# Optimization experiments

Measured on AMD Instinct MI355X. Metric: run time of the kernel, lower is better.

## Reference

```python
import math
import jax, jax.numpy as jnp
from jax import lax

D_MODEL = 1024
BATCH = 4
SEQ = 8192
DEPTH = 4

GRID_W = 64
CTX_LEN = 256
N_EVEN = (DEPTH + 1) // 2
N_ODD = DEPTH // 2

D_CONV = 256
CONV_WIDTH = 3
RWKV_HEADS = 12
RWKV_HD = 64
D_RWKV = RWKV_HEADS * RWKV_HD
LORA_DECAY = 64
LORA_A = 64
LORA_G = 128
RWKV_COLS = 3 * D_RWKV + 2 * LORA_DECAY + 2 * LORA_A + LORA_G
D_IN_EVEN = 3 * D_CONV + RWKV_COLS
DECAY_SCALE = math.exp(-0.5)
GN_EPS = 64e-5
DIFF_HEADS = 6
DIFF_HD = 64
DIFF_VD = 2 * DIFF_HD
D_DIFF = DIFF_HEADS * DIFF_VD
AXIS_DIM = DIFF_HD // 2
ROPE_BASE = 10000.0
Q_BLOCK = 128
GMLP_GROUPS = 4
D_GMLP = 256
GMLP_GD = D_GMLP // GMLP_GROUPS
GMLP_CHUNK = 128
D_IN_ODD = 3 * D_DIFF + 2 * D_GMLP
N_EXPERTS = 16
EC_FACTOR = 2
D_EXPERT = 2048
ALPHA = (2.0 * DEPTH) ** 0.25
BETA = (8.0 * DEPTH) ** -0.25
LN_EPS = 1e-5
RMS_EPS = 1e-5


def layer_norm(x, g, b, eps=LN_EPS):
    xf = x.astype(jnp.float32)
    mu = jnp.mean(xf, axis=-1, keepdims=True)
    var = jnp.mean(jnp.square(xf - mu), axis=-1, keepdims=True)
    return ((xf - mu) * lax.rsqrt(var + eps)).astype(x.dtype) * g + b


def rms_norm(x, g):
    xf = x.astype(jnp.float32)
    return (xf * lax.rsqrt(jnp.mean(jnp.square(xf), axis=-1, keepdims=True) + RMS_EPS)).astype(x.dtype) * g


def shift_prev(u):
    return jnp.pad(u, ((0, 0), (1, 0), (0, 0)))[:, :-1]


def shift_next(u):
    return jnp.pad(u, ((0, 0), (0, 1), (0, 0)))[:, 1:]


def short_conv_mixer(p, conv_w):
    bg, cg, xin = jnp.split(p, 3, axis=-1)
    u = cg * xin
    return bg * (conv_w[0] * shift_prev(u) + conv_w[1] * u + conv_w[2] * shift_next(u))


def rwkv_features(p, shift_mu, decay_up, decay_0, a_up, a_0, g_up, k_xi, k_alpha):
    B, T, _ = p.shape
    H, K = RWKV_HEADS, RWKV_HD
    p = p + shift_mu * (0.5 * (shift_prev(p) + shift_next(p)) - p)
    r, k, v, dd, da, dg = jnp.split(
        p, [D_RWKV, 2 * D_RWKV, 3 * D_RWKV, 3 * D_RWKV + 2 * LORA_DECAY,
            3 * D_RWKV + 2 * LORA_DECAY + 2 * LORA_A], axis=-1)
    dd = dd.reshape(B, T, 2, LORA_DECAY)
    da = da.reshape(B, T, 2, LORA_A)
    w = jnp.exp(-DECAY_SCALE * jax.nn.sigmoid(decay_0 + jnp.einsum("btdr,drc->btdc", jnp.tanh(dd), decay_up)))
    a = jax.nn.sigmoid(a_0 + jnp.einsum("btdr,drc->btdc", da, a_up))
    g = jax.nn.sigmoid(dg) @ g_up
    kk = (k * k_xi).reshape(B, T, H, K)
    kk = kk * lax.rsqrt(jnp.sum(jnp.square(kk.astype(jnp.float32)), axis=-1, keepdims=True) + 1e-12).astype(kk.dtype)
    w = w.reshape(B, T, 2, H, K)
    a = a.reshape(B, T, 2, H, K)
    k_rep = k.reshape(B, T, 1, H, K) * (1.0 + (a - 1.0) * k_alpha.reshape(H, K))
    return (r.reshape(B, T, H, K), w, kk, a, k_rep, v.reshape(B, T, H, K), g)


def wkv_scan(s0, feats, d, reverse):
    r, w, kk, a, k_rep, v, _ = feats

    def step(s, inp):
        r_t, w_t, kk_t, a_t, k_t, v_t = inp
        sa = jnp.einsum("bhvk,bhk->bhv", s, kk_t)
        s = (s * w_t[:, :, None, :] - sa[..., None] * (kk_t * a_t)[:, :, None, :]
             + v_t[..., None] * k_t[:, :, None, :])
        return s, jnp.einsum("bhvk,bhk->bhv", s, r_t)

    xs = tuple(jnp.swapaxes(z, 0, 1).astype(jnp.float32)
               for z in (r, w[:, :, d], kk, a[:, :, d], k_rep[:, :, d], v))
    s_final, ys = lax.scan(step, s0, xs, reverse=reverse)
    return s_final, jnp.swapaxes(ys, 0, 1)


def rwkv_output(y, feats, r_bonus, gn_g, gn_b):
    r, _, _, _, k_rep, v, g = feats
    B, T = r.shape[:2]
    H, K = RWKV_HEADS, RWKV_HD
    yn = layer_norm(y.astype(r.dtype), gn_g.reshape(H, K), gn_b.reshape(H, K), eps=GN_EPS)
    bonus = jnp.sum(r * jnp.mean(k_rep, axis=2) * r_bonus.reshape(H, K), axis=-1, keepdims=True) * v
    return g * (yn + bonus).reshape(B, T, D_RWKV)


def rwkv_mixer(pc, px, shift_mu, decay_up, decay_0, a_up, a_0, g_up, k_xi, k_alpha,
               r_bonus, gn_g, gn_b, ctx_out):
    fc = rwkv_features(pc, shift_mu, decay_up, decay_0, a_up, a_0, g_up, k_xi, k_alpha)
    fx = rwkv_features(px, shift_mu, decay_up, decay_0, a_up, a_0, g_up, k_xi, k_alpha)
    B = px.shape[0]
    y_c, y_x = [], []
    for d, rev in ((0, False), (1, True)):
        s0 = jnp.zeros((B, RWKV_HEADS, RWKV_HD, RWKV_HD), jnp.float32)
        s_ctx, yc_d = wkv_scan(s0, fc, d, rev)
        _, yx_d = wkv_scan(s_ctx, fx, d, rev)
        y_c.append(yc_d)
        y_x.append(yx_d)
    out_x = rwkv_output(y_x[0] + y_x[1], fx, r_bonus, gn_g, gn_b)
    out_c = rwkv_output(y_c[0] + y_c[1], fc, r_bonus, gn_g, gn_b) if ctx_out else None
    return out_c, out_x


def even_mixer(hc, hx, w_in, w_out, conv_w, shift_mu, decay_up, decay_0, a_up, a_0, g_up,
               k_xi, k_alpha, r_bonus, gn_g, gn_b, ctx_out):
    px = hx @ w_in
    pc = hc @ (w_in if ctx_out else w_in[:, 3 * D_CONV:])
    rw_c_in = pc[..., 3 * D_CONV:] if ctx_out else pc
    rw_c, rw_x = rwkv_mixer(rw_c_in, px[..., 3 * D_CONV:], shift_mu, decay_up, decay_0, a_up, a_0,
                            g_up, k_xi, k_alpha, r_bonus, gn_g, gn_b, ctx_out)
    yx = jnp.concatenate([short_conv_mixer(px[..., :3 * D_CONV], conv_w), rw_x], axis=-1) @ w_out
    yc = None
    if ctx_out:
        yc = jnp.concatenate([short_conv_mixer(pc[..., :3 * D_CONV], conv_w), rw_c], axis=-1) @ w_out
    return yc, yx


def axial_rope_tables(T):
    rows = T // GRID_W
    row = jnp.repeat(jnp.arange(rows), GRID_W).astype(jnp.float32)
    col = jnp.tile(jnp.arange(GRID_W), rows).astype(jnp.float32)
    inv = ROPE_BASE ** (-jnp.arange(0, AXIS_DIM, 2, dtype=jnp.float32) / AXIS_DIM)
    ang_r = row[:, None] * inv
    ang_c = col[:, None] * inv
    return jnp.cos(ang_r), jnp.sin(ang_r), jnp.cos(ang_c), jnp.sin(ang_c)


def rotate(x, cos, sin):
    x1, x2 = jnp.split(x, 2, axis=-1)
    cos = cos[None, :, None, None, :].astype(x.dtype)
    sin = sin[None, :, None, None, :].astype(x.dtype)
    return jnp.concatenate([x1 * cos - x2 * sin, x1 * sin + x2 * cos], axis=-1)


def axial_rope(x, tables):
    cr, sr, cc, sc = tables
    return jnp.concatenate([rotate(x[..., :AXIS_DIM], cr, sr), rotate(x[..., AXIS_DIM:], cc, sc)], axis=-1)


def diff_attn(q, k, v, lam):
    s = jnp.einsum("bhmqd,bhmkd->bhmqk", q, k).astype(jnp.float32) * (DIFF_HD ** -0.5)
    p = jax.nn.softmax(s, axis=-1)
    pd = (p[:, :, 0] - lam * p[:, :, 1]).astype(v.dtype)
    return jnp.einsum("bhqk,bhkv->bhqv", pd, v)


def diff_attention_mixer(qc, kc, vc, qx, kx, vx, lam_q1, lam_k1, lam_q2, lam_k2, subln_g, lam_init):
    B, T, _ = qx.shape
    tables = axial_rope_tables(T)

    def split_qk(z):
        return z.reshape(B, z.shape[1], DIFF_HEADS, 2, DIFF_HD)

    def to_bhm(z):
        return jnp.transpose(z, (0, 2, 3, 1, 4))

    def v_heads(z):
        return jnp.transpose(z.reshape(B, z.shape[1], DIFF_HEADS, DIFF_VD), (0, 2, 1, 3))

    def head_norm(o):
        return (rms_norm(o, subln_g) * (1.0 - lam_init)).reshape(B, o.shape[1], D_DIFF)

    lam = (jnp.exp(jnp.sum(lam_q1 * lam_k1).astype(jnp.float32))
           - jnp.exp(jnp.sum(lam_q2 * lam_k2).astype(jnp.float32)) + lam_init)
    kc_h, vc_h = to_bhm(split_qk(kc)), v_heads(vc)
    qx_h = to_bhm(axial_rope(split_qk(qx), tables))
    k_all = jnp.concatenate([kc_h, to_bhm(axial_rope(split_qk(kx), tables))], axis=3)
    v_all = jnp.concatenate([vc_h, v_heads(vx)], axis=2)
    nb = T // Q_BLOCK
    q_blocks = jnp.moveaxis(qx_h.reshape(B, DIFF_HEADS, 2, nb, Q_BLOCK, DIFF_HD), 3, 0)
    o_blocks = lax.map(lambda qb: diff_attn(qb, k_all, v_all, lam), q_blocks)
    out_x = head_norm(jnp.transpose(o_blocks, (1, 0, 3, 2, 4)).reshape(B, T, DIFF_HEADS, DIFF_VD))
    out_c = None
    if qc is not None:
        o_c = diff_attn(to_bhm(split_qk(qc)), kc_h, vc_h, lam)
        out_c = head_norm(jnp.transpose(o_c, (0, 2, 1, 3)))
    return out_c, out_x


def chunk_gmlp(p, ln_g, ln_b, ws, bs):
    B, T, _ = p.shape
    u, v = jnp.split(jax.nn.gelu(p, approximate=False), 2, axis=-1)
    v = layer_norm(v, ln_g, ln_b).reshape(B, T // GMLP_CHUNK, GMLP_CHUNK, GMLP_GROUPS, GMLP_GD)
    mixed = jnp.einsum("gpq,bnqgc->bnpgc", ws, v) + jnp.transpose(bs)[None, None, :, :, None]
    return u * mixed.reshape(B, T, D_GMLP)


def odd_mixer(hc, hx, w_in, w_out, lam_q1, lam_k1, lam_q2, lam_k2, subln_g,
              gmlp_ln_g, gmlp_ln_b, gmlp_ws, gmlp_bs, lam_init, ctx_out):
    px = hx @ w_in
    qx, kx, vx, gx = jnp.split(px, [D_DIFF, 2 * D_DIFF, 3 * D_DIFF], axis=-1)
    if ctx_out:
        qc, kc, vc, gc = jnp.split(hc @ w_in, [D_DIFF, 2 * D_DIFF, 3 * D_DIFF], axis=-1)
    else:
        kc, vc = jnp.split(hc @ w_in[:, D_DIFF:3 * D_DIFF], 2, axis=-1)
        qc, gc = None, None
    att_c, att_x = diff_attention_mixer(qc, kc, vc, qx, kx, vx, lam_q1, lam_k1, lam_q2, lam_k2,
                                        subln_g, lam_init)
    yx = jnp.concatenate([att_x, chunk_gmlp(gx, gmlp_ln_g, gmlp_ln_b, gmlp_ws, gmlp_bs)], axis=-1) @ w_out
    yc = None
    if ctx_out:
        yc = jnp.concatenate([att_c, chunk_gmlp(gc, gmlp_ln_g, gmlp_ln_b, gmlp_ws, gmlp_bs)], axis=-1) @ w_out
    return yc, yx


def expert_choice_ffn(h, w_router, w_e1, w_e3, w_e2):
    B, T, _ = h.shape
    cap = EC_FACTOR * T // N_EXPERTS
    aff = jax.nn.softmax(jnp.einsum("btd,de->bte", h, w_router).astype(jnp.float32), axis=-1)
    gate, idx = lax.top_k(jnp.swapaxes(aff, 1, 2), cap)
# ... rest of the reference not shown
```

## Files before the change

kernel.hip:

```cpp
#include <hip/hip_runtime.h>
#include <cstdio>
#include <cstdint>
#include <cmath>

#ifndef MK_MULTI
#define MK_MULTI 0
#endif
#ifndef CHUNKED_SCAN
#define CHUNKED_SCAN 1
#endif

#define GAS __attribute__((address_space(1)))
#define LAS __attribute__((address_space(3)))
typedef unsigned short bf16_t;
typedef short bf16x8 __attribute__((ext_vector_type(8)));
typedef float f32x4 __attribute__((ext_vector_type(4)));
typedef float f32x2 __attribute__((ext_vector_type(2)));
typedef float f32x16 __attribute__((ext_vector_type(16)));
typedef unsigned u32x4 __attribute__((ext_vector_type(4)));
typedef unsigned u32x2 __attribute__((ext_vector_type(2)));
typedef __bf16 bf16x2_t __attribute__((ext_vector_type(2)));

constexpr int NB = 4, TT = 8192, DM = 1024, NLAT = NB * TT, CTXL = 256, NCTX = NB * CTXL, MROWS = NLAT + NCTX;
constexpr int DEPTH = 4;
// ... 461 lines not shown
    C.gw = blockIdx.x * NWAVES + C.wave; C.NGW = C.G * NWAVES;
}
#define GLOBAL_PTR(T, v) ((T*)(__attribute__((address_space(1))) T*)(v))
__device__ __forceinline__ void ldargs(Args& A, LAS unsigned char* lds) {
    LAS const u32x2* tb = (LAS const u32x2*)(lds + LDS_PTAB); asm volatile("" : "+v"(tb));
#pragma unroll
    for (int i = 0; i < 37; ++i) { const u32x2 v = tb[i]; A.in[i] = GLOBAL_PTR(const float, ((unsigned long long)(unsigned)__builtin_amdgcn_readfirstlane((int)v.y) << 32) | (unsigned)__builtin_amdgcn_readfirstlane((int)v.x)); }
    { const u32x2 v = tb[37]; A.out = GLOBAL_PTR(float, ((unsigned long long)(unsigned)__builtin_amdgcn_readfirstlane((int)v.y) << 32) | (unsigned)__builtin_amdgcn_readfirstlane((int)v.x)); }
    { const u32x2 v = tb[38]; A.ws = GLOBAL_PTR(unsigned char, ((unsigned long long)(unsigned)__builtin_amdgcn_readfirstlane((int)v.y) << 32) | (unsigned)__builtin_amdgcn_readfirstlane((int)v.x)); }
    A.lo = 0; A.hi = 0;
}
__device__ __forceinline__ int row_mi(int row) { return row < NLAT ? (row >> 13) : 4; }

__device__ __forceinline__ void phase_init(const Ctx& C, const Args& A) {
    unsigned char* ws = A.ws;
    float* MOD = (float*)(ws + WS_MOD);
    LAS float* sv = (LAS float*)C.lds;
    LAS float* red = sv + 5 * 1024;
    for (int i = C.tid; i < 5 * 1024; i += NTHR) { const int v = i >> 10, k = i & 1023; const float c = (v < 4) ? A.in[I_C][v * DM + k] : A.in[I_CCTX][k]; sv[i] = c / (1.f + __expf(-c)); }
    __syncthreads();
    const int j = C.tid & 127, kp = C.tid >> 7;
    for (int it = blockIdx.x; it < DEPTH * 48; it += C.G) {
        const int l = it / 48, cg = it % 48, col = cg * 128 + j;
        const float* W = A.in[I_WMOD] + (size_t)l * DM * 6144 + col;
        float a0 = 0.f, a1 = 0.f, a2 = 0.f, a3 = 0.f, a4 = 0.f;
#pragma unroll 32
        for (int k = kp * 256; k < kp * 256 + 256; ++k) { const float w = W[(size_t)k * 6144];     a0 += sv[k] * w; a1 += sv[1024 + k] * w; a2 += sv[2048 + k] * w; a3 += sv[3072 + k] * w; a4 += sv[4096 + k] * w; }
        red[(kp * 5 + 0) * 128 + j] = a0; red[(kp * 5 + 1) * 128 + j] = a1; red[(kp * 5 + 2) * 128 + j] = a2; red[(kp * 5 + 3) * 128 + j] = a3; red[(kp * 5 + 4) * 128 + j] = a4;
        __syncthreads();
        for (int o = C.tid; o < 5 * 128; o += NTHR) { const int v = o >> 7, jj = o & 127; const int cc = cg * 128 + jj;
            const float s = red[(0 * 5 + v) * 128 + jj] + red[(1 * 5 + v) * 128 + jj] + red[(2 * 5 + v) * 128 + jj] + red[(3 * 5 + v) * 128 + jj];
            MOD[((size_t)l * 5 + v) * 6144 + cc] = s + A.in[I_BMOD][l * 6144 + cc]; }
        __syncthreads();
    }
    if (blockIdx.x == C.G - 1) { float* rope = (float*)(ws + WS_ROPE);
        for (int i = C.tid; i < 192 * 16; i += NTHR) { const int pos = i >> 4, j = i & 15; const float ang = (float)(pos < 128 ? pos : pos - 128) * powf(10000.f, -(float)j * (1.f / 16.f));
            rope[i] = cosf(ang); rope[192 * 16 + i] = sinf(ang); } }
}

__device__ __forceinline__ void transpose_item(const float* W, int ldw, int k0, int n0, bf16_t* WT, int ldt, int drow0, LAS float* scr, int lane) {
    { float v[64]; const float* src = W + (size_t)k0 * ldw + n0 + lane;
#pragma unroll
      for (int k = 0; k < 64; ++k) v[k] = __builtin_nontemporal_load(src + (size_t)k * ldw);
#pragma unroll
      for (int k = 0; k < 64; ++k) scr[k * 65 + lane] = v[k]; }
    asm volatile("s_waitcnt lgkmcnt(0)" ::: "memory");
    const int c = lane & 7;
#pragma unroll
    for (int j = 0; j < 8; ++j) { const int n = (lane >> 3) + 8 * j; const LAS float* s = scr + (8 * c) * 65 + n;
        u32x4 o; o.x = pk2(s[0 * 65], s[1 * 65]); o.y = pk2(s[2 * 65], s[3 * 65]); o.z = pk2(s[4 * 65], s[5 * 65]); o.w = pk2(s[6 * 65], s[7 * 65]);
        *(u32x4*)(WT + (size_t)(drow0 + n) * ldt + k0 + 8 * c) = o; }
    asm volatile("s_waitcnt lgkmcnt(0)" ::: "memory");
}
__device__ __forceinline__ void conv_items(const Ctx& C, const Args& A, int l, int gw, int NGW, bool do_in, bool do_out, bool do_exp) {
    unsigned char* ws = A.ws;
    const int i2 = l >> 1; const bool odd = (l & 1);
    LAS float* scr = (LAS float*)C.lds + C.wave * (64 * 65);
    bf16_t* WIN = (bf16_t*)(ws + WS_WIN); bf16_t* WOUT = (bf16_t*)(ws + WS_WOUT); bf16_t* WE13 = (bf16_t*)(ws + WS_WE13 + (size_t)(l & 1) * WE13_BYTES); bf16_t* WE2 = (bf16_t*)(ws + WS_WE2 + (size_t)(l & 1) * WE2_BYTES);
    const int nin = odd ? D_IN_ODD : D_IN_EVEN;
    const float* win = odd ? A.in[I_OWIN] + (size_t)i2 * DM * D_IN_ODD : A.in[I_EWIN] + (size_t)i2 * DM * D_IN_EVEN;
    const float* wout = odd ? A.in[I_OWOUT] + (size_t)i2 * DM * DM : A.in[I_EWOUT] + (size_t)i2 * DM * DM;
    const int n_in = do_in ? 16 * (nin / 64) : 0, n_out = do_out ? 16 * 16 : 0, n_e13 = do_exp ? NEXP * 2 * 16 * 32 : 0, n_e2 = do_exp ? NEXP * 32 * 16 : 0;
    const int total = n_in + n_out + n_e13 + n_e2;
    for (int it = gw; it < total; it += NGW) {
        int r = it;
        if (r < n_in) { const int nb = nin / 64, kb = r / nb, nn = r % nb; transpose_item(win, nin, kb * 64, nn * 64, WIN, DM, nn * 64, scr, C.lane); continue; } r -= n_in;
        if (r < n_out) { const int kb = r / 16, nn = r % 16; transpose_item(wout, DM, kb * 64, nn * 64, WOUT, DM, nn * 64, scr, C.lane); continue; } r -= n_out;
        if (r < n_e13) { const int e = r / 1024, q = r % 1024, mat = q / 512, q2 = q % 512, kb = q2 / 32, nn = q2 % 32;
            const float* W = (mat ? A.in[I_WE3] : A.in[I_WE1]) + ((size_t)l * NEXP + e) * DM * D_EXP;
            const int f0 = nn * 64; const int drow = (f0 >> 7) * 256 + mat * 128 + (f0 & 127);
            transpose_item(W, D_EXP, kb * 64, f0, WE13 + (size_t)e * 4096 * DM, DM, drow, scr, C.lane); continue; } r -= n_e13;
        { const int e = r / 512, q = r % 512, kb = q / 16, nn = q % 16;
            const float* W = A.in[I_WE2] + ((size_t)l * NEXP + e) * D_EXP * DM;
            transpose_item(W, DM, kb * 64, nn * 64, WE2 + (size_t)e * DM * D_EXP, D_EXP, nn * 64, scr, C.lane); }
    }
}
__device__ __forceinline__ void phase_conv(const Ctx& C, const Args& A, int l) {
    unsigned char* ws = A.ws;
    const int i2 = l >> 1; const bool odd = (l & 1);
    bf16_t* WIN = (bf16_t*)(ws + WS_WIN);
    const bool early = CHUNKED_SCAN && odd;
    if (l > 0) conv_items(C, A, l, C.gw, C.NGW, !early, true, !early);
    if (!odd) {
        u32x4* z = (u32x4*)(WIN + (size_t)D_IN_EVEN * DM);
        unsigned zz = 0u; asm volatile("" : "+v"(zz));
        for (int i = blockIdx.x * NTHR + C.tid; i < (D_IN_EVEN_PAD - D_IN_EVEN) * DM / 8; i += C.G * NTHR) z[i] = (u32x4){zz, zz, zz, zz};
        bf16_t* WL = (bf16_t*)(ws + WS_WLORA);
        const float* dup = A.in[I_DUP] + (size_t)i2 * 2 * 64 * 768; const float* aup = A.in[I_AUP] + (size_t)i2 * 2 * 64 * 768; const float* gup = A.in[I_GUP] + (size_t)i2 * 128 * 768;
        for (int i = blockIdx.x * NTHR + C.tid; i < LORA_N * LORA_K; i += C.G * NTHR) {
            const int kk = i / LORA_N, n = i % LORA_N, seg = n / 768, col = n % 768; float v = 0.f;
            if (seg == 0) { if (kk < 64) v = dup[(size_t)(0 * 64 + kk) * 768 + col]; }
            else if (seg == 1) { if (kk >= 64 && kk < 128) v = dup[(size_t)(1 * 64 + kk - 64) * 768 + col]; }
            else if (seg == 2) { if (kk >= 128 && kk < 192) v = aup[(size_t)(0 * 64 + kk - 128) * 768 + col]; }
            else if (seg == 3) { if (kk >= 192 && kk < 256) v = aup[(size_t)(1 * 64 + kk - 192) * 768 + col]; }
            else { if (kk >= 256) v = gup[(size_t)(kk - 256) * 768 + col]; }
            WL[(size_t)n * LORA_K + kk] = (bf16_t)f2bf(v);
        }
    }
}

__device__ __forceinline__ void phase_modh(const Ctx& C, const Args& A, int l) {
    bf16_t* H = (bf16_t*)(A.ws + WS_H); const float* MOD = (const float*)(A.ws + WS_MOD) + (size_t)l * 5 * 6144;
    const float* xin = A.in[I_X]; const float* cin = A.in[I_CTX] - (size_t)NLAT * DM;
#define MODH_SRC(row_) (((row_) < NLAT ? xin : cin) + (size_t)(row_) * DM)
    const int row0 = (int)(((long)C.gw * MROWS) / C.NGW), row1 = (int)(((long)(C.gw + 1) * MROWS) / C.NGW);
    f32x4 shr[4], scr_[4], xn[4]; int cmi = -1;
    if (row0 < row1) {
#pragma unroll
        for (int j = 0; j < 4; ++j) xn[j] = *(const f32x4*)(MODH_SRC(row0) + 4 * C.lane + 256 * j); }
#pragma unroll
    for (int j = 0; j < 4; ++j) { shr[j] = (f32x4){0.f, 0.f, 0.f, 0.f}; scr_[j] = shr[j]; }
    for (int row = row0; row < row1; ++row) {
        const int mi = row_mi(row);
        if (mi != cmi) { cmi = mi; const float* md = MOD + mi * 6144;
#pragma unroll
            for (int j = 0; j < 4; ++j) { const int col = 4 * C.lane + 256 * j; shr[j] = *(const f32x4*)(md + col); scr_[j] = *(const f32x4*)(md + DM + col) + 1.f; } }
        f32x4 x[4];
#pragma unroll
        for (int j = 0; j < 4; ++j) x[j] = xn[j];
        if (row + 1 < row1) {
#pragma unroll
            for (int j = 0; j < 4; ++j) xn[j] = *(const f32x4*)(MODH_SRC(row + 1) + 4 * C.lane + 256 * j); }
#pragma unroll
        for (int j = 0; j < 4; ++j) { const int col = 4 * C.lane + 256 * j; const f32x4 h = x[j] * scr_[j] + shr[j]; u32x2 o; o.x = pk2(h[0], h[1]); o.y = pk2(h[2], h[3]); *(u32x2*)(H + (size_t)row * DM + col) = o; }
    }
}

__device__ __forceinline__ f32x4 ld4bf(const bf16_t* p) { const u32x2 u = *(const u32x2*)p; return (f32x4){bflo(u.x), bfhi(u.x), bflo(u.y), bfhi(u.y)}; }
__device__ __forceinline__ void st4bf(bf16_t* p, f32x4 v) { u32x2 o; o.x = pk2(v[0], v[1]); o.y = pk2(v[2], v[3]); *(u32x2*)p = o; }
__device__ __forceinline__ void seq_info(int row, bool& hasp, bool& hasn) {
    if (row < NLAT) { const int t = row & (TT - 1); hasp = t > 0; hasn = t < TT - 1; }
    else { const int t = (row - NLAT) & (CTXL - 1); hasp = t > 0; hasn = t < CTXL - 1; }
}
struct Ef1Row { u32x2 bg, ua, ub, m[11]; };
__device__ __forceinline__ f32x4 bf4(u32x2 u) { return (f32x4){bflo(u.x), bfhi(u.x), bflo(u.y), bfhi(u.y)}; }
// ... 263 lines not shown
#pragma unroll
          for (int j = 0; j < 16; ++j) *(LAS bf16_t*)(L + CS_GT + c * (CSP * 2) + (4 * j + q) * 2) = (bf16_t)f2bf(-acc2[j >> 1][j & 1]); }
        CS_BAR();
        unsigned char* outp = CHK + (size_t)cu * 32768;
        for (int job = C.wave; job < 16; job += NWAVES) { const int p = job >> 2, ti = (job >> 1) & 1, tj = job & 1;
            f32x16 acc;
            if (p == 0) {
                const LAS unsigned char* rp = L + CS_RT + (tj * 32 + r32) * (CSP * 2) + (ti * 32 + 4 * hi) * 2;
#pragma unroll
                for (int g = 0; g < 4; ++g) { const u32x2 u = *(const LAS u32x2*)(rp + g * 16); acc[4 * g] = bflo(u.x); acc[4 * g + 1] = bfhi(u.x); acc[4 * g + 2] = bflo(u.y); acc[4 * g + 3] = bfhi(u.y); }
                cs_mma(acc, L + CS_GT, L + CS_N2, ti, tj, r32, hi);
#pragma unroll
                for (int g = 0; g < 4; ++g) { u32x2 o; o.x = pk2(acc[4 * g], acc[4 * g + 1]); o.y = pk2(acc[4 * g + 2], acc[4 * g + 3]);
                    *(u32x2*)(outp + 8192 + (((tj * 4 + 2 * ti + (g >> 1)) * 64 + (g & 1) * 32 + r32) * 16) + hi * 8) = o; } }
            else if (p == 1) {
#pragma unroll
                for (int i = 0; i < 16; ++i) acc[i] = 0.f;
                cs_mma(acc, L + CS_KB, L + CS_RT, ti, tj, r32, hi);
                const int t = tj * 32 + r32;
#pragma unroll
                for (int reg = 0; reg < 16; ++reg) { const int i = ti * 32 + crow(reg, hi); acc[reg] = (i <= t) ? acc[reg] : 0.f; }
                cs_mma(acc, L + CS_GT + 64 * (CSP * 2), L + CS_N2, ti, tj, r32, hi);
                cs_store_t(L + CS_Z, acc, ti, tj, r32, hi); }
            else if (p == 2) {
#pragma unroll
                for (int i = 0; i < 16; ++i) acc[i] = 0.f;
                cs_mma<true>(acc, L + CS_GT, L + CS_BHT, ti, tj, r32, hi);
                const int k = tj * 32 + r32; const float gl = ((const LAS float*)(L + CS_GL))[k];
#pragma unroll
                for (int reg = 0; reg < 16; ++reg) { const int cc = ti * 32 + crow(reg, hi); acc[reg] += (cc == k) ? gl : 0.f; }
#pragma unroll
                for (int g = 0; g < 4; ++g) { u32x2 o; o.x = pk2(acc[4 * g], acc[4 * g + 1]); o.y = pk2(acc[4 * g + 2], acc[4 * g + 3]);
                    *(u32x2*)(outp + (((tj * 4 + 2 * ti + (g >> 1)) * 64 + (g & 1) * 32 + r32) * 16) + hi * 8) = o; } }
            else {
                const int krow = tj * 32 + r32; const LAS unsigned char* kp = L + CS_KHT + krow * (CSP * 2) + hi * 8;
#pragma unroll
                for (int g = 0; g < 4; ++g) { const u32x2 u = *(const LAS u32x2*)(kp + (((ti * 4 + g) ^ ((krow >> 3) & 7)) * 16)); acc[4 * g] = bflo(u.x); acc[4 * g + 1] = bfhi(u.x); acc[4 * g + 2] = bflo(u.y); acc[4 * g + 3] = bfhi(u.y); }
                cs_mma<true>(acc, L + CS_GT + 64 * (CSP * 2), L + CS_BHT, ti, tj, r32, hi);
                cs_store_t(L + CS_U, acc, ti, tj, r32, hi); } }
        CS_BAR();
        { const int p = C.wave >> 2, ti = (C.wave >> 1) & 1, tj = C.wave & 1;
          f32x16 acc;
#pragma unroll
          for (int i = 0; i < 16; ++i) acc[i] = 0.f;
          cs_mma<true>(acc, L + (p ? CS_U : CS_Z), L + CS_VMT, ti, tj, r32, hi);
          unsigned char* op = outp + (p ? 16384 : 24576) + ((ti * 2 + tj) * 64 + C.lane) * 32;
          u32x4 o0, o1; o0.x = pk2(acc[0], acc[1]); o0.y = pk2(acc[2], acc[3]); o0.z = pk2(acc[4], acc[5]); o0.w = pk2(acc[6], acc[7]);
          o1.x = pk2(acc[8], acc[9]); o1.y = pk2(acc[10], acc[11]); o1.z = pk2(acc[12], acc[13]); o1.w = pk2(acc[14], acc[15]);
          *(u32x4*)op = o0; *(u32x4*)(op + 16) = o1; }
        CS_BAR();
    }
}
__device__ __forceinline__ void phase_csb(const Ctx& C, const Args& A, int l) {
    if ((int)blockIdx.x >= CS_UNITS) { conv_items(C, A, l + 1, ((int)blockIdx.x - CS_UNITS) * NWAVES + C.wave, (C.G - CS_UNITS) * NWAVES, true, false, true); return; }
    const unsigned char* CHK = A.ws + WS_CHK;
    LAS unsigned char* L = C.lds;
    const int r32 = C.lane & 31, hi = C.lane >> 5;
    const bool isS = C.wave < 4; const int ti = (C.wave >> 1) & 1, tj = C.wave & 1;
    for (int unit = blockIdx.x; unit < CS_UNITS; unit += C.G) {
        const int d = unit & 1, h = (unit >> 1) % 12, b = unit / 24;
        float* Y = (float*)(A.ws + WS_Y) + (size_t)d * MROWS * 768;
        for (int i = C.tid; i < 2 * CS_MAT / 4; i += NTHR) ((LAS unsigned*)L)[i] = 0u;
        CS_BAR();
        bf16x8 afA[4], afB[4], afC[4]; u32x4 cA0, cA1, cB0, cB1, cC0, cC1;
#define CSB_LOAD(A4, C0, C1, ch_) do { const unsigned char* op_ = CHK + ((size_t)unit * CS_NCH + (ch_)) * 32768; \
            const unsigned char* am_ = op_ + (isS ? 0 : 8192) + (ti * 4 * 64 + C.lane) * 16;     \
            _Pragma("unroll") for (int ks = 0; ks < 4; ++ks) A4[ks] = *(const bf16x8*)(am_ + ks * 1024); \
            const unsigned char* cp_ = op_ + (isS ? 16384 : 24576) + ((ti * 2 + tj) * 64 + C.lane) * 32; C0 = *(const u32x4*)cp_; C1 = *(const u32x4*)(cp_ + 16); } while (0)
#define CSB_STEP(A4, C0, C1, ch_) do { \
            const LAS unsigned char* Sb = L + ((ch_) & 1) * CS_MAT; LAS unsigned char* Sn = L + (((ch_) + 1) & 1) * CS_MAT; \
            f32x16 acc; \
            acc[0] = bflo(C0.x); acc[1] = bfhi(C0.x); acc[2] = bflo(C0.y); acc[3] = bfhi(C0.y); acc[4] = bflo(C0.z); acc[5] = bfhi(C0.z); acc[6] = bflo(C0.w); acc[7] = bfhi(C0.w); \
            acc[8] = bflo(C1.x); acc[9] = bfhi(C1.x); acc[10] = bflo(C1.y); acc[11] = bfhi(C1.y); acc[12] = bflo(C1.z); acc[13] = bfhi(C1.z); acc[14] = bflo(C1.w); acc[15] = bfhi(C1.w); \
            const LAS unsigned char* bp = Sb + (tj * 32 + r32) * (CSP * 2) + hi * 16; \
            _Pragma("unroll") for (int ks = 0; ks < 4; ++ks) acc = __builtin_amdgcn_mfma_f32_32x32x16_bf16(A4[ks], *(const LAS bf16x8*)(bp + ks * 32), acc, 0, 0, 0); \
            if (isS) { cs_store_t(Sn, acc, ti, tj, r32, hi); }     \
            else {     \
                const int step0 = (ch_) * CS_L; const int sgn = d ? -1 : 1; \
                const int row0 = (step0 < CTXL) ? (NLAT + b * CTXL + (d ? CTXL - 1 - step0 : step0)) : (b * TT + (d ? TT - 1 - (step0 - CTXL) : step0 - CTXL)); \
                float* yp = Y + (size_t)(row0 + sgn * (ti * 32 + 4 * hi)) * 768 + h * 64 + tj * 32 + r32; const long ys = (long)sgn * 768; \
                _Pragma("unroll") for (int reg = 0; reg < 16; ++reg) yp[ys * ((reg & 3) + 8 * (reg >> 2))] = acc[reg]; } \
            CS_BAR(); } while (0)
        CSB_LOAD(afA, cA0, cA1, 0); CSB_LOAD(afB, cB0, cB1, 1);
        static_assert(CS_NCH % 3 == 0, "chunk loop is unrolled by three");
        for (int ch = 0; ch < CS_NCH; ch += 3) {
            if (ch == 0) CSB_LOAD(afC, cC0, cC1, 2);
            CSB_STEP(afA, cA0, cA1, ch);     if (ch + 3 < CS_NCH) CSB_LOAD(afA, cA0, cA1, ch + 3);
            CSB_STEP(afB, cB0, cB1, ch + 1); if (ch + 4 < CS_NCH) CSB_LOAD(afB, cB0, cB1, ch + 4);
            CSB_STEP(afC, cC0, cC1, ch + 2); if (ch + 5 < CS_NCH) CSB_LOAD(afC, cC0, cC1, ch + 5);
        }
        CS_BAR();
    }
#undef CSB_LOAD
#undef CSB_STEP
}

#undef CS_BAR
struct Ef2Row { f32x4 y0[3], y1[3]; u32x2 r[3], v[3], k0[3], k1[3], g[3]; };
__device__ __forceinline__ void ef2_load(Ef2Row& R, const float* Y0, const float* Y1, const unsigned char* SCN, const bf16_t* G, int row, int lane) {
#pragma unroll
    for (int it = 0; it < 3; ++it) { const int c = it * 256 + 4 * lane, head = c >> 6, kx = c & 63;
        R.y0[it] = *(const f32x4*)(Y0 + (size_t)row * 768 + c); R.y1[it] = *(const f32x4*)(Y1 + (size_t)row * 768 + c);
        const unsigned char* base = SCN + (size_t)(row * 12 + head) * SC_REC + kx * 2;
        R.r[it] = *(const u32x2*)(base + SC_R); R.v[it] = *(const u32x2*)(base + SC_V); R.k0[it] = *(const u32x2*)(base + SC_KR); R.k1[it] = *(const u32x2*)(base + SC_KR + 256);
        R.g[it] = *(const u32x2*)(G + (size_t)row * 768 + c); }
}
__device__ __forceinline__ void phase_ef2(const Ctx& C, const Args& A, int l) {
// ... 417 lines not shown
    pg8::EpiBf16 E{(bf16_t*)(ws + WS_P), P_LD}; pg8::gemm_phase(lds, g, S, E); }
GEMM_FN void gphase_in_odd(LAS unsigned char* lds, unsigned char* ws, int G) {
    int bx = blockIdx.x; asm volatile("" : "+s"(bx), "+s"(G));
    pg8::Gemm g{(const bf16_t*)(ws + WS_H), (const bf16_t*)(ws + WS_WIN), DM}; pg8::Order<0> S; S.init(MROWS / 256, D_IN_ODD / 256, G, bx, nullptr, 0);
    pg8::EpiOdd E{(bf16_t*)(ws + WS_P), (bf16_t*)(ws + WS_Q), (bf16_t*)(ws + WS_KA), (const float*)(ws + WS_ROPE)}; pg8::gemm_phase(lds, g, S, E); }
GEMM_FN void gphase_lora(LAS unsigned char* lds, unsigned char* ws, const float* d0, const float* a0, const float* kal, int G) {
    int bx = blockIdx.x; asm volatile("" : "+s"(bx), "+s"(G));
    pg8::Gemm g{(const bf16_t*)(ws + WS_LIN), (const bf16_t*)(ws + WS_WLORA), LORA_K}; pg8::Order<0> S; S.init(MROWS / 256, LORA_N / 256, G, bx, nullptr, 0);
    pg8::EpiLora E{ws + WS_SCN, (bf16_t*)(ws + WS_G), d0, a0, kal}; pg8::gemm_phase(lds, g, S, E); }
GEMM_FN void gphase_out(LAS unsigned char* lds, unsigned char* ws, const float* modl, int G, const float* xin, const float* cin) {
    int bx = blockIdx.x; asm volatile("" : "+s"(bx), "+s"(G));
    pg8::Gemm g{(const bf16_t*)(ws + WS_A2), (const bf16_t*)(ws + WS_WOUT), DM}; pg8::Order<0> S; S.init(MROWS / 256, DM / 256, G, bx, nullptr, 0);
    pg8::EpiRes E{(float*)(ws + WS_X), modl, xin, cin}; pg8::gemm_phase(lds, g, S, E); }
GEMM_FN void gphase_e1(LAS unsigned char* lds, unsigned char* ws, int G, int l) {
    int bx = blockIdx.x; asm volatile("" : "+s"(bx), "+s"(G));
    pg8::Gemm g{(const bf16_t*)(ws + WS_H), (const bf16_t*)(ws + WS_WE13 + (size_t)(l & 1) * WE13_BYTES), DM}; pg8::EpiSwiGLU E{(bf16_t*)(ws + WS_HID)};
    pg8::OrderExp<1> S; S.init(4096 / 256, G, bx, (const int*)(ws + WS_IDX), (long)4096 * DM); pg8::gemm_phase(lds, g, S, E); }
GEMM_FN void gphase_e2(LAS unsigned char* lds, unsigned char* ws, int G, int l) {
    int bx = blockIdx.x; asm volatile("" : "+s"(bx), "+s"(G));
    pg8::Gemm g{(const bf16_t*)(ws + WS_HID), (const bf16_t*)(ws + WS_WE2 + (size_t)(l & 1) * WE2_BYTES), D_EXP}; pg8::EpiYE E{(bf16_t*)(ws + WS_YE), (const float*)(ws + WS_GATE)};
    pg8::OrderExp<2> S; S.init(DM / 256, G, bx, nullptr, (long)DM * D_EXP); pg8::gemm_phase(lds, g, S, E); }

constexpr int NSLOT = 13;
constexpr int NSTEP = 1 + DEPTH * NSLOT;
__global__ void __launch_bounds__(NTHR, 2) mk_fwd(Args KA) {
    extern __shared__ __attribute__((aligned(16))) unsigned char lds_raw[];
    volatile LAS unsigned* MISC = (volatile LAS unsigned*)((LAS unsigned char*)lds_raw + LDS_MISC);
    if (threadIdx.x < 16) MISC[threadIdx.x] = 0u;
    if (threadIdx.x == 0) { LAS unsigned long long* tb = (LAS unsigned long long*)((LAS unsigned char*)lds_raw + LDS_PTAB);
#pragma unroll
        for (int i = 0; i < 37; ++i) tb[i] = (unsigned long long)KA.in[i];
        tb[37] = (unsigned long long)KA.out; tb[38] = (unsigned long long)KA.ws; }
    __syncthreads();
    const int lo = KA.lo, hi = KA.hi;
    unsigned bar_x = 0;
    if (hi - lo > 1) { const XcdBarrier b0 = xcd_barrier_post((unsigned*)(KA.ws + WS_CTL), MISC); bar_x = b0.x; }
#ifndef PH_MASK
#define PH_MASK 0xFFFFFF
#endif
#ifndef REP_MASK
#define REP_MASK 0
#endif
#define PH_BIT(k) (((k) == 0) ? 0 : 1 + ((k) - 1) % NSLOT + (((k) - 1) % NSLOT >= 2 && ((k) - 1) % NSLOT <= 3 && odd ? 12 : 0))
#define RUN(k, ...) do { if (((PH_MASK >> PH_BIT(k)) & 1) && lo <= (k) && (k) < hi) { const int nrep = ((REP_MASK >> PH_BIT(k)) & 1) ? 2 : 1; \
        _Pragma("unroll 1") for (int rep = 0; rep < nrep; ++rep) { \
        Ctx C; mkctx(C, (LAS unsigned char*)lds_raw); Args A; ldargs(A, (LAS unsigned char*)lds_raw); unsigned char* ws = A.ws; \
        const float* MODL = (const float*)(ws + WS_MOD) + (size_t)l * 5 * 6144; (void)MODL; \
        __VA_ARGS__; if ((k) + 1 < hi || rep + 1 < nrep) { XcdBarrier bar; bar.bar = (unsigned*)(ws + WS_CTL); bar.x = bar_x; bar.st = MISC; xcd_barrier(bar); } } } } while (0)
    { const bool odd = false; const int l = 0; RUN(0, { phase_init(C, A); __syncthreads(); conv_items(C, A, 0, C.gw, C.NGW, true, true, true); }); }
#pragma unroll 1
    for (int l = 0; l < DEPTH; ++l) {
        const int sb = 1 + l * NSLOT; const bool odd = l & 1;
        if (!(CHUNKED_SCAN && odd)) { RUN(sb + 0, { phase_conv(C, A, l); if (l == 0) phase_modh(C, A, 0); }); }
        if (odd) { RUN(sb + 1, gphase_in_odd(C.lds, ws, C.G)); } else { RUN(sb + 1, gphase_in(C.lds, ws, D_IN_EVEN_PAD / 256, C.G)); }
        if (!odd) {
            RUN(sb + 2, phase_ef1(C, A, l));
            RUN(sb + 3, { const int i2 = l >> 1; gphase_lora(C.lds, ws, A.in[I_D0] + (size_t)i2 * 2 * 768, A.in[I_A0] + (size_t)i2 * 2 * 768, A.in[I_KAL] + (size_t)i2 * 768, C.G); });
#if CHUNKED_SCAN
            RUN(sb + 4, phase_csa(C, A));
            RUN(sb + 5, phase_csb(C, A, l));
#else
            RUN(sb + 4, phase_scan(C, A));
#endif
            RUN(sb + 6, phase_ef2(C, A, l));
        } else {
            RUN(sb + 2, phase_of1(C, A, l));
            RUN(sb + 3, phase_attn(C, A, l));
        }
        RUN(sb + 7, gphase_out(C.lds, ws, MODL, C.G, l == 0 ? A.in[I_X] : (const float*)(ws + WS_X), l == 0 ? A.in[I_CTX] : (const float*)(ws + WS_X) + (size_t)NLAT * DM));
        RUN(sb + 8, phase_rt(C, A, l));
        RUN(sb + 9, phase_tk(C, A));
        RUN(sb + 10, gphase_e1(C.lds, ws, C.G, l));
        RUN(sb + 11, gphase_e2(C.lds, ws, C.G, l));
        RUN(sb + 12, { phase_cb(C, A, l); if (CHUNKED_SCAN && !odd && l + 1 < DEPTH) { __syncthreads(); conv_items(C, A, l + 1, C.gw, C.NGW, false, true, false); } });
    }
#undef RUN
}

#ifdef PHASE_PROBE
#define PROBE_PRE extern __shared__ __attribute__((aligned(16))) unsigned char lds_raw[]; Ctx C; mkctx(C, (LAS unsigned char*)lds_raw); unsigned char* ws = A.ws; (void)ws;
__global__ void __launch_bounds__(NTHR, 2) pr_init(Args A) { PROBE_PRE phase_init(C, A); }
__global__ void __launch_bounds__(NTHR, 2) pr_conv(Args A) { PROBE_PRE phase_conv(C, A, A.lo); }
__global__ void __launch_bounds__(NTHR, 2) pr_modh(Args A) { PROBE_PRE phase_modh(C, A, A.lo); }
__global__ void __launch_bounds__(NTHR, 2) pr_ef1(Args A) { PROBE_PRE phase_ef1(C, A, A.lo); }
__global__ void __launch_bounds__(NTHR, 2) pr_scan(Args A) { PROBE_PRE phase_scan(C, A); }
__global__ void __launch_bounds__(NTHR, 2) pr_ef2(Args A) { PROBE_PRE phase_ef2(C, A, A.lo); }
__global__ void __launch_bounds__(NTHR, 2) pr_csa(Args A) { PROBE_PRE phase_csa(C, A); }
__global__ void __launch_bounds__(NTHR, 2) pr_csb(Args A) { PROBE_PRE phase_csb(C, A, A.lo); }
__global__ void __launch_bounds__(NTHR, 2) pr_of1(Args A) { PROBE_PRE phase_of1(C, A, A.lo); }
__global__ void __launch_bounds__(NTHR, 2) pr_attn(Args A) { PROBE_PRE phase_attn(C, A, A.lo); }
__global__ void __launch_bounds__(NTHR, 2) pr_rt(Args A) { PROBE_PRE phase_rt(C, A, A.lo); }
__global__ void __launch_bounds__(NTHR, 2) pr_tk(Args A) { PROBE_PRE phase_tk(C, A); }
__global__ void __launch_bounds__(NTHR, 2) pr_cb(Args A) { PROBE_PRE phase_cb(C, A, A.lo); }
__global__ void __launch_bounds__(NTHR, 2) pr_gemm_in(Args A) { PROBE_PRE pg8::Gemm g{(const bf16_t*)(ws + WS_H), (const bf16_t*)(ws + WS_WIN), DM}; pg8::Order<0> S; S.init(MROWS / 256, A.lo, C.G, (int)blockIdx.x, nullptr, 0);
                      pg8::EpiBf16 E{(bf16_t*)(ws + WS_P), P_LD}; pg8::gemm_phase(C.lds, g, S, E); }
__global__ void __launch_bounds__(NTHR, 2) pr_gemm_lora(Args A) { PROBE_PRE pg8::Gemm g{(const bf16_t*)(ws + WS_LIN), (const bf16_t*)(ws + WS_WLORA), LORA_K}; pg8::Order<0> S; S.init(MROWS / 256, LORA_N / 256, C.G, (int)blockIdx.x, nullptr, 0);
                          const int i2 = A.lo; pg8::EpiLora E{ws + WS_SCN, (bf16_t*)(ws + WS_G), A.in[I_D0] + (size_t)i2 * 2 * 768, A.in[I_A0] + (size_t)i2 * 2 * 768, A.in[I_KAL] + (size_t)i2 * 768};
                          pg8::gemm_phase(C.lds, g, S, E); }
__global__ void __launch_bounds__(NTHR, 2) pr_gemm_out(Args A) { PROBE_PRE pg8::Gemm g{(const bf16_t*)(ws + WS_A2), (const bf16_t*)(ws + WS_WOUT), DM}; pg8::Order<0> S; S.init(MROWS / 256, DM / 256, C.G, (int)blockIdx.x, nullptr, 0);
                      pg8::EpiRes E{(float*)(ws + WS_X), (const float*)(ws + WS_MOD), (const float*)(ws + WS_X), (const float*)(ws + WS_X) + (size_t)NLAT * DM}; pg8::gemm_phase(C.lds, g, S, E); }
__global__ void __launch_bounds__(NTHR, 2) pr_gemm_e1(Args A) { PROBE_PRE pg8::Gemm g{(const bf16_t*)(ws + WS_H), (const bf16_t*)(ws + WS_WE13), DM}; pg8::Order<1> S; S.init(NEXP * 17, 4096 / 256, C.G, (int)blockIdx.x, (const int*)(ws + WS_IDX), (long)4096 * DM);
                      pg8::EpiSwiGLU E{(bf16_t*)(ws + WS_HID)}; pg8::gemm_phase(C.lds, g, S, E); }
__global__ void __launch_bounds__(NTHR, 2) pr_gemm_e2(Args A) { PROBE_PRE pg8::Gemm g{(const bf16_t*)(ws + WS_HID), (const bf16_t*)(ws + WS_WE2), D_EXP}; pg8::Order<2> S; S.init(NEXP * 17, DM / 256, C.G, (int)blockIdx.x, nullptr, (long)DM * D_EXP);
                       pg8::EpiYE E{(bf16_t*)(ws + WS_YE), (const float*)(ws + WS_GATE)}; pg8::gemm_phase(C.lds, g, S, E); }
#endif

extern "C" void kernel_launch(void* const* d_in, const int* in_sizes, int n_in, void* d_out, int out_size, void* d_ws, size_t ws_size, hipStream_t stream) {
    static int grid = 0;
    if (grid == 0) {
        if (n_in != 37 || out_size != NLAT * DM || ws_size < WS_END) { fprintf(stderr, "kernel_launch: unexpected shapes: n_in %d out %d ws %zu (need %zu)\n", n_in, out_size, ws_size, (size_t)WS_END); grid = -1; return; }
        int dev = 0, cus = 0, per_cu = 0;
        if (hipGetDevice(&dev) != hipSuccess || hipDeviceGetAttribute(&cus, hipDeviceAttributeMultiprocessorCount, dev) != hipSuccess) { grid = -1; return; }
        if (hipFuncSetAttribute((const void*)mk_fwd, hipFuncAttributeMaxDynamicSharedMemorySize, LDS_BYTES) != hipSuccess) { fprintf(stderr, "kernel_launch: hipFuncSetAttribute failed\n"); grid = -1; return; }
        if (hipOccupancyMaxActiveBlocksPerMultiprocessor(&per_cu, (const void*)mk_fwd, NTHR, LDS_BYTES) != hipSuccess || per_cu < 1) fprintf(stderr, "kernel_launch: occupancy query reports %d\n", per_cu);
        (void)hipGetLastError();
        grid = cus;
    }
    if (grid < 0) return;
    (void)hipMemsetAsync((char*)d_ws + WS_CTL, 0, CTL_BYTES, stream);
    Args a{};
    for (int i = 0; i < 37; ++i) a.in[i] = (const float*)d_in[i];
    a.out = (float*)d_out; a.ws = (unsigned char*)d_ws;
#if MK_MULTI
    for (int k = 0; k < NSTEP; ++k) {
// ... 12 lines not shown
```

Measured before the change: 11.69 ms.

## Spread next-layer expert weight transposes into idle tail blocks of earlier phases

The next layer's expert-weight fp32→bf16 transposes are split into item index ranges. Each range now runs on blocks that would otherwise sit idle at the tail of the input-projection, odd-layer first-stage, output-projection and top-k phases. The remaining items stay in the later conversion phases (csb for odd layers, conv for even ones), which shortens those phases. This trades a shorter serial conversion window for extra work on a few blocks during other phases. It relies on hardcoded range boundaries and on block-count assumptions matching the grid size.

New measurement: 11.65 ms, median of 2. About the same (-0.3%).

```diff
diff --git a/kernel.hip b/kernel.hip
--- a/kernel.hip
+++ b/kernel.hip
@@ -537,7 +537,9 @@
         *(u32x4*)(WT + (size_t)(drow0 + n) * ldt + k0 + 8 * c) = o; }
     asm volatile("s_waitcnt lgkmcnt(0)" ::: "memory");
 }
-__device__ __forceinline__ void conv_items(const Ctx& C, const Args& A, int l, int gw, int NGW, bool do_in, bool do_out, bool do_exp) {
+constexpr int XW_IN_HI = 3200, XW_OUT_HI = 7040, XW_TK_HI = 9088;
+constexpr int YW_IN_HI = 1344, YW_OF_HI = 6144, YW_OUT_HI = 9984, YW_TK_HI = 12032;
+__device__ __forceinline__ void conv_items(const Ctx& C, const Args& A, int l, int gw, int NGW, bool do_in, bool do_out, bool do_exp, int lo = 0, int hi = 1 << 30) {
     unsigned char* ws = A.ws;
     const int i2 = l >> 1; const bool odd = (l & 1);
     LAS float* scr = (LAS float*)C.lds + C.wave * (64 * 65);
@@ -546,8 +548,8 @@
     const float* win = odd ? A.in[I_OWIN] + (size_t)i2 * DM * D_IN_ODD : A.in[I_EWIN] + (size_t)i2 * DM * D_IN_EVEN;
     const float* wout = odd ? A.in[I_OWOUT] + (size_t)i2 * DM * DM : A.in[I_EWOUT] + (size_t)i2 * DM * DM;
     const int n_in = do_in ? 16 * (nin / 64) : 0, n_out = do_out ? 16 * 16 : 0, n_e13 = do_exp ? NEXP * 2 * 16 * 32 : 0, n_e2 = do_exp ? NEXP * 32 * 16 : 0;
-    const int total = n_in + n_out + n_e13 + n_e2;
-    for (int it = gw; it < total; it += NGW) {
+    const int total = (n_in + n_out + n_e13 + n_e2) < hi ? (n_in + n_out + n_e13 + n_e2) : hi;
+    for (int it = lo + gw; it < total; it += NGW) {
         int r = it;
         if (r < n_in) { const int nb = nin / 64, kb = r / nb, nn = r % nb; transpose_item(win, nin, kb * 64, nn * 64, WIN, DM, nn * 64, scr, C.lane); continue; } r -= n_in;
         if (r < n_out) { const int kb = r / 16, nn = r % 16; transpose_item(wout, DM, kb * 64, nn * 64, WOUT, DM, nn * 64, scr, C.lane); continue; } r -= n_out;
@@ -565,7 +567,8 @@
     const int i2 = l >> 1; const bool odd = (l & 1);
     bf16_t* WIN = (bf16_t*)(ws + WS_WIN);
     const bool early = CHUNKED_SCAN && odd;
-    if (l > 0) conv_items(C, A, l, C.gw, C.NGW, !early, true, !early);
+    if (l > 0) { if (early || !CHUNKED_SCAN) conv_items(C, A, l, C.gw, C.NGW, !early, true, !early);
+                 else { conv_items(C, A, l, C.gw, C.NGW, true, true, false); conv_items(C, A, l, C.gw, C.NGW, false, false, true, YW_TK_HI); } }
     if (!odd) {
         u32x4* z = (u32x4*)(WIN + (size_t)D_IN_EVEN * DM);
         unsigned zz = 0u; asm volatile("" : "+v"(zz));
@@ -935,7 +938,8 @@
     }
 }
 __device__ __forceinline__ void phase_csb(const Ctx& C, const Args& A, int l) {
-    if ((int)blockIdx.x >= CS_UNITS) { conv_items(C, A, l + 1, ((int)blockIdx.x - CS_UNITS) * NWAVES + C.wave, (C.G - CS_UNITS) * NWAVES, true, false, true); return; }
+    if ((int)blockIdx.x >= CS_UNITS) { const int gwf = ((int)blockIdx.x - CS_UNITS) * NWAVES + C.wave, ngwf = (C.G - CS_UNITS) * NWAVES;
+        conv_items(C, A, l + 1, gwf, ngwf, true, false, false); conv_items(C, A, l + 1, gwf, ngwf, false, false, true, XW_TK_HI); return; }
     const unsigned char* CHK = A.ws + WS_CHK;
     LAS unsigned char* L = C.lds;
     const int r32 = C.lane & 31, hi = C.lane >> 5;
@@ -1459,7 +1463,12 @@
     for (int l = 0; l < DEPTH; ++l) {
         const int sb = 1 + l * NSLOT; const bool odd = l & 1;
         if (!(CHUNKED_SCAN && odd)) { RUN(sb + 0, { phase_conv(C, A, l); if (l == 0) phase_modh(C, A, 0); }); }
-        if (odd) { RUN(sb + 1, gphase_in_odd(C.lds, ws, C.G)); } else { RUN(sb + 1, gphase_in(C.lds, ws, D_IN_EVEN_PAD / 256, C.G)); }
+        if (odd) { RUN(sb + 1, { gphase_in_odd(C.lds, ws, C.G);
+                   const int tail = ((MROWS / 256) * (D_IN_ODD / 256)) % C.G;
+                   if (CHUNKED_SCAN && l + 1 < DEPTH && tail > 0 && (int)blockIdx.x >= tail) conv_items(C, A, l + 1, ((int)blockIdx.x - tail) * NWAVES + C.wave, (C.G - tail) * NWAVES, false, false, true, 0, YW_IN_HI); }); }
+        else { RUN(sb + 1, { gphase_in(C.lds, ws, D_IN_EVEN_PAD / 256, C.G);
+                   const int tail = ((MROWS / 256) * (D_IN_EVEN_PAD / 256)) % C.G;
+                   if (CHUNKED_SCAN && l + 1 < DEPTH && tail > 0 && (int)blockIdx.x >= tail) conv_items(C, A, l + 1, ((int)blockIdx.x - tail) * NWAVES + C.wave, (C.G - tail) * NWAVES, false, false, true, 0, XW_IN_HI); }); }
         if (!odd) {
             RUN(sb + 2, phase_ef1(C, A, l));
             RUN(sb + 3, { const int i2 = l >> 1; gphase_lora(C.lds, ws, A.in[I_D0] + (size_t)i2 * 2 * 768, A.in[I_A0] + (size_t)i2 * 2 * 768, A.in[I_KAL] + (size_t)i2 * 768, C.G); });
@@ -1471,12 +1480,17 @@
 #endif
             RUN(sb + 6, phase_ef2(C, A, l));
         } else {
-            RUN(sb + 2, phase_of1(C, A, l));
+            RUN(sb + 2, { phase_of1(C, A, l);
+                   const int busy2 = 256 + 8 * 7 - C.G;
+                   if (CHUNKED_SCAN && l + 1 < DEPTH && busy2 > 0 && (int)blockIdx.x >= busy2) conv_items(C, A, l + 1, ((int)blockIdx.x - busy2) * NWAVES + C.wave, (C.G - busy2) * NWAVES, false, false, true, YW_IN_HI, YW_OF_HI); });
             RUN(sb + 3, phase_attn(C, A, l));
         }
-        RUN(sb + 7, gphase_out(C.lds, ws, MODL, C.G, l == 0 ? A.in[I_X] : (const float*)(ws + WS_X), l == 0 ? A.in[I_CTX] : (const float*)(ws + WS_X) + (size_t)NLAT * DM));
+        RUN(sb + 7, { gphase_out(C.lds, ws, MODL, C.G, l == 0 ? A.in[I_X] : (const float*)(ws + WS_X), l == 0 ? A.in[I_CTX] : (const float*)(ws + WS_X) + (size_t)NLAT * DM);
+                   const int tail = ((MROWS / 256) * (DM / 256)) % C.G;
+                   if (CHUNKED_SCAN && l + 1 < DEPTH && tail > 0 && (int)blockIdx.x >= tail) conv_items(C, A, l + 1, ((int)blockIdx.x - tail) * NWAVES + C.wave, (C.G - tail) * NWAVES, false, false, true, odd ? YW_OF_HI : XW_IN_HI, odd ? YW_OUT_HI : XW_OUT_HI); });
         RUN(sb + 8, phase_rt(C, A, l));
-        RUN(sb + 9, phase_tk(C, A));
+        RUN(sb + 9, { phase_tk(C, A);
+                   if (CHUNKED_SCAN && l + 1 < DEPTH && (int)blockIdx.x >= 128) conv_items(C, A, l + 1, ((int)blockIdx.x - 128) * NWAVES + C.wave, (C.G - 128) * NWAVES, false, false, true, odd ? YW_OUT_HI : XW_OUT_HI, odd ? YW_TK_HI : XW_TK_HI); });
         RUN(sb + 10, gphase_e1(C.lds, ws, C.G, l));
         RUN(sb + 11, gphase_e2(C.lds, ws, C.G, l));
         RUN(sb + 12, { phase_cb(C, A, l); if (CHUNKED_SCAN && !odd && l + 1 < DEPTH) { __syncthreads(); conv_items(C, A, l + 1, C.gw, C.NGW, false, true, false); } });
```
